# Kernel optimization log

Hardware: AMD Instinct MI355X
Metric: run time of the kernel (lower is better)

Reference implementation:

```python
"""Hybrid autoregressive decoder trunk with four interleaved token mixers.

Layer i uses token mixer (i mod 4) alone and is followed by a dense squared-ReLU MLP:
  0: chunked spatial-gating MLP (gMLP style, causal 128x128 position mixing per channel group)
  1: short gated convolution (LFM2 style, B * conv3(C * h))
  2: multi-scale causal pooling (PoolFormer style, windows 2/4/8/16 per channel group)
  3: DSA sparse attention (lightning indexer -> top-k -> gathered MLA-style latent MQA attention)
Pre-RMSNorm before every sub-layer, plain residual adds, final RMSNorm. NoPE.

Inputs: x (BATCH, SEQ, D_MODEL) float32 plus per-layer weights (leading dim = number of
layers of that mixer type). Output: (BATCH, SEQ, D_MODEL).
"""
import jax, jax.numpy as jnp
from jax import lax

D_MODEL = 1024
BATCH = 16
SEQ = 4096
DEPTH = 4

N_MIXERS = 4
EPS = 1e-6
D_FF = 4 * D_MODEL

A_CHUNK = 128
A_GROUPS = 8
A_WIDTH = D_MODEL
A_GDIM = A_WIDTH // A_GROUPS

B_WIDTH = D_MODEL
B_KSIZE = 3

C_WINDOWS = (2, 4, 8, 16)
C_GROUPS = len(C_WINDOWS)
C_GDIM = D_MODEL // C_GROUPS

D_HEADS = 16
D_LAT = 128
D_VDIM = D_MODEL // D_HEADS
D_IDX_HEADS = 8
D_IDX_DIM = 64
D_TOPK_MAX = 256
D_QBLOCK = 128
D_SPLITS = (D_HEADS * D_LAT,
            D_HEADS * D_LAT + D_LAT,
            D_HEADS * D_LAT + D_LAT + D_IDX_HEADS * D_IDX_DIM,
            D_HEADS * D_LAT + D_LAT + D_IDX_HEADS * D_IDX_DIM + D_IDX_DIM)
D_IN_COLS = D_SPLITS[-1] + D_IDX_HEADS


def _type_counts():
    return [sum(1 for i in range(DEPTH) if i % N_MIXERS == m) for m in range(N_MIXERS)]


def rmsnorm(x, g):
    xf = x.astype(jnp.float32)
    y = xf * lax.rsqrt(jnp.mean(xf * xf, axis=-1, keepdims=True) + EPS)
    return (y * g.astype(jnp.float32)).astype(x.dtype)


def mixer_chunked_sgu(h, w_in, v_g, w_s, b_s, w_out):
    bsz, L, _ = h.shape
    z = jax.nn.gelu(h @ w_in)
    u, v = jnp.split(z, 2, axis=-1)
    v = rmsnorm(v, v_g)
    n = L // A_CHUNK
    v = v.reshape(bsz, n, A_CHUNK, A_GROUPS, A_GDIM)
    causal = jnp.tril(jnp.ones((A_CHUNK, A_CHUNK), dtype=bool))
    ws = jnp.where(causal[None], w_s, jnp.zeros_like(w_s)).astype(v.dtype)
    s = jnp.einsum('gts,bnsgc->bntgc', ws, v) + b_s.T.astype(v.dtype)[None, None, :, :, None]
    s = s.reshape(bsz, L, A_WIDTH)
    return (u * s) @ w_out


def mixer_short_conv(h, w_in, conv_w, w_out):
    bg, cg, hv = jnp.split(h @ w_in, 3, axis=-1)
    z = cg * hv
    y = lax.conv_general_dilated(z, conv_w.astype(z.dtype), window_strides=(1,),
                                 padding=[(B_KSIZE - 1, 0)],
                                 dimension_numbers=('NWC', 'WIO', 'NWC'),
                                 feature_group_count=B_WIDTH)
    return (bg * y) @ w_out


def mixer_multiscale_pool(h, w_in, w_grp, scale):
    bsz, L, _ = h.shape
    z = h @ w_in
    zf = z.astype(jnp.float32).reshape(bsz, L, C_GROUPS, C_GDIM)
    cs = jnp.cumsum(zf, axis=1)
    cs = jnp.concatenate([jnp.zeros_like(cs[:, :1]), cs], axis=1)
    t = jnp.arange(L)
    pooled = []
    for g, w in enumerate(C_WINDOWS):
        lo = jnp.maximum(t + 1 - w, 0)
        seg = cs[:, 1:, g] - cs[:, lo, g]
        cnt = (t + 1 - lo).astype(jnp.float32)
        pooled.append(seg / cnt[None, :, None])
    pooled = jnp.stack(pooled, axis=2) - zf
    y = jnp.einsum('blgc,gcd->blgd', pooled.astype(z.dtype), w_grp)
    return y.reshape(bsz, L, D_MODEL) * scale


def mixer_dsa(h, w_in, kv_g, w_uv, w_out):
    bsz, L, _ = h.shape
    topk = min(D_TOPK_MAX, L // 4)
    q, c, qi, ki, wi = jnp.split(h @ w_in, list(D_SPLITS), axis=-1)
    q = q.reshape(bsz, L, D_HEADS, D_LAT)
    c = rmsnorm(c, kv_g)
    qi = qi.reshape(bsz, L, D_IDX_HEADS, D_IDX_DIM)
    wi = wi * (D_IDX_HEADS ** -0.5 * D_IDX_DIM ** -0.5)
    n_blk = L // D_QBLOCK
    key_pos = jnp.arange(L)

    def to_blocks(a):
        return a.reshape(bsz, n_blk, D_QBLOCK, *a.shape[2:]).swapaxes(0, 1)

    def block(args):
        qb, qib, wib, blk = args
        qpos = blk * D_QBLOCK + jnp.arange(D_QBLOCK)
        logits = jnp.einsum('bthd,bsd->bths', qib, ki)
        score = jnp.einsum('bths,bth->bts', jax.nn.relu(logits).astype(jnp.float32),
                           wib.astype(jnp.float32))
        causal = key_pos[None, :] <= qpos[:, None]
        score = jnp.where(causal[None], score, -jnp.inf)
        _, idx = lax.top_k(score, topk)
        kv_sel = jax.vmap(lambda cb, ib: cb[ib])(c, idx)
        valid = idx <= qpos[None, :, None]
        att = jnp.einsum('bthd,btkd->bthk', qb, kv_sel).astype(jnp.float32) * (D_LAT ** -0.5)
        att = jnp.where(valid[:, :, None, :], att, -jnp.inf)
        p = jax.nn.softmax(att, axis=-1).astype(c.dtype)
        return jnp.einsum('bthk,btkd->bthd', p, kv_sel)

    o = lax.map(block, (to_blocks(q), to_blocks(qi), to_blocks(wi), jnp.arange(n_blk)))
    o = o.swapaxes(0, 1).reshape(bsz, L, D_HEADS, D_LAT)
    o = jnp.einsum('blhc,hcv->blhv', o, w_uv).reshape(bsz, L, D_HEADS * D_VDIM)
    return o @ w_out


def channel_mlp(h, w1, w2):
    a = jax.nn.relu(h @ w1)
    return (a * a) @ w2


def setup_inputs(seed: int = 0) -> dict:
    key = jax.random.key(seed)
    ks = iter(jax.random.split(key, 32))
    nA, nB, nC, nD = _type_counts()
    f32 = jnp.float32

    def nrm(shape, scale):
        return jax.random.normal(next(ks), shape, f32) * scale

    def gain(shape):
        return 1.0 + 0.02 * jax.random.normal(next(ks), shape, f32)

    return {
        "x": jax.random.normal(next(ks), (BATCH, SEQ, D_MODEL), f32),
        "norm_mix_g": gain((DEPTH, D_MODEL)),
        "norm_mlp_g": gain((DEPTH, D_MODEL)),
        "final_g": gain((D_MODEL,)),
        "a_w_in": nrm((nA, D_MODEL, 2 * A_WIDTH), D_MODEL ** -0.5),
        "a_v_g": gain((nA, A_WIDTH)),
        "a_w_s": nrm((nA, A_GROUPS, A_CHUNK, A_CHUNK), A_CHUNK ** -0.5),
        "a_b_s": gain((nA, A_GROUPS, A_CHUNK)),
        "a_w_out": nrm((nA, A_WIDTH, D_MODEL), A_WIDTH ** -0.5),
        "b_w_in": nrm((nB, D_MODEL, 3 * B_WIDTH), D_MODEL ** -0.5),
        "b_conv_w": nrm((nB, B_KSIZE, 1, B_WIDTH), B_KSIZE ** -0.5),
        "b_w_out": nrm((nB, B_WIDTH, D_MODEL), B_WIDTH ** -0.5),
        "c_w_in": nrm((nC, D_MODEL, D_MODEL), D_MODEL ** -0.5),
        "c_w_grp": nrm((nC, C_GROUPS, C_GDIM, C_GDIM), C_GDIM ** -0.5),
        "c_scale": gain((nC, D_MODEL)),
        "d_w_in": nrm((nD, D_MODEL, D_IN_COLS), D_MODEL ** -0.5),
        "d_kv_g": gain((nD, D_LAT)),
        "d_w_uv": nrm((nD, D_HEADS, D_LAT, D_VDIM), D_LAT ** -0.5),
        "d_w_out": nrm((nD, D_HEADS * D_VDIM, D_MODEL), (D_HEADS * D_VDIM) ** -0.5),
        "mlp_w1": nrm((DEPTH, D_MODEL, D_FF), D_MODEL ** -0.5),
        "mlp_w2": nrm((DEPTH, D_FF, D_MODEL), D_FF ** -0.5),
    }


def reference(x, norm_mix_g, norm_mlp_g, final_g, a_w_in, a_v_g, a_w_s, a_b_s, a_w_out,
              b_w_in, b_conv_w, b_w_out, c_w_in, c_w_grp, c_scale,
              d_w_in, d_kv_g, d_w_uv, d_w_out, mlp_w1, mlp_w2):
    for i in range(DEPTH):
        m, j = i % N_MIXERS, i // N_MIXERS
        h = rmsnorm(x, norm_mix_g[i])
        if m == 0:
            y = mixer_chunked_sgu(h, a_w_in[j], a_v_g[j], a_w_s[j], a_b_s[j], a_w_out[j])
        elif m == 1:
            y = mixer_short_conv(h, b_w_in[j], b_conv_w[j], b_w_out[j])
        elif m == 2:
            y = mixer_multiscale_pool(h, c_w_in[j], c_w_grp[j], c_scale[j])
        else:
            y = mixer_dsa(h, d_w_in[j], d_kv_g[j], d_w_uv[j], d_w_out[j])
        x = x + y
        x = x + channel_mlp(rmsnorm(x, norm_mlp_g[i]), mlp_w1[i], mlp_w2[i])
    return rmsnorm(x, final_g)
```

## Files before the change

kernel.hip:

```cpp
#include <hip/hip_runtime.h>
#include <hip/hip_cooperative_groups.h>
#include <cstdio>
namespace cg = cooperative_groups;

#ifndef PROBE_DUP
#define PROBE_DUP 0
#endif
#ifndef PROBE_TOPK
#define PROBE_TOPK 0
#endif
#define LAS __attribute__((address_space(3)))
typedef unsigned short bf16_t;
typedef short bf16x8 __attribute__((ext_vector_type(8)));
typedef float f32x4 __attribute__((ext_vector_type(4)));
typedef float f32x2 __attribute__((ext_vector_type(2)));
typedef unsigned u32x4 __attribute__((ext_vector_type(4)));
typedef unsigned u32x2 __attribute__((ext_vector_type(2)));
typedef unsigned short u16x4 __attribute__((ext_vector_type(4)));

constexpr int MTOK = 65536, DM = 1024, SEQ = 4096;
constexpr size_t MiB = 1ull << 20;
constexpr size_t WS_XB = 0;
constexpr size_t WS_BIG = 128 * MiB;
constexpr size_t WS_CN = 640 * MiB;
// ... 2 lines not shown
constexpr size_t WS_BAR = 688 * MiB;
constexpr size_t WS_W = 692 * MiB;
constexpr size_t W_A_IN = WS_W + 0 * MiB, W_A_OUT = WS_W + 4 * MiB, W_A_S = WS_W + 6 * MiB, W_B_IN = WS_W + 7 * MiB, W_B_OUT = WS_W + 13 * MiB,
                 W_C_IN = WS_W + 15 * MiB, W_C_GRP = WS_W + 17 * MiB, W_D_IN = WS_W + 18 * MiB, W_D_COMB = WS_W + 24 * MiB, W_1 = WS_W + 28 * MiB, W_2 = WS_W + 60 * MiB;
constexpr int DSA_LD = 2816;
constexpr int LDS_BYTES = 131072 + 1024;
constexpr int NPHASE = 23;

struct Params {
    const float *x, *norm_mix_g, *norm_mlp_g, *final_g, *a_w_in, *a_v_g, *a_w_s, *a_b_s, *a_w_out, *b_w_in, *b_conv_w, *b_w_out, *c_w_in, *c_w_grp, *c_scale,
        *d_w_in, *d_kv_g, *d_w_uv, *d_w_out, *mlp_w1, *mlp_w2;
    float* out; unsigned char* ws; int ph_lo, ph_hi;
};

__device__ __forceinline__ unsigned cvt_pk_bf16(float lo, float hi) { unsigned r; asm volatile("v_cvt_pk_bf16_f32 %0, %1, %2" : "=v"(r) : "v"(lo), "v"(hi)); return r; }
__device__ __forceinline__ int opaque_tid() { int t = threadIdx.x; asm volatile("" : "+v"(t)); return t; }
__device__ __forceinline__ float bflo(unsigned w) { return __uint_as_float(w << 16); }
__device__ __forceinline__ float bfhi(unsigned w) { return __uint_as_float(w & 0xffff0000u); }
__device__ __forceinline__ float wave_sum(float v) {
#pragma unroll
    for (int o = 32; o; o >>= 1) v += __shfl_xor(v, o);
    return v;
}
__device__ __forceinline__ float sum16(const float* p) { const f32x4 a = *(const f32x4*)p, b = *(const f32x4*)(p + 4), c = *(const f32x4*)(p + 8), d = *(const f32x4*)(p + 12);
    return (((a[0] + a[1]) + (a[2] + a[3])) + ((b[0] + b[1]) + (b[2] + b[3]))) + (((c[0] + c[1]) + (c[2] + c[3])) + ((d[0] + d[1]) + (d[2] + d[3]))); }
__device__ __forceinline__ float xrow16_max(float x) {
    auto s = __builtin_amdgcn_permlane16_swap(__float_as_uint(x), __float_as_uint(x), false, false);
    x = fmaxf(__uint_as_float(s[0]), __uint_as_float(s[1]));
    auto t = __builtin_amdgcn_permlane32_swap(__float_as_uint(x), __float_as_uint(x), false, false);
    return fmaxf(__uint_as_float(t[0]), __uint_as_float(t[1]));
}
// ... 109 lines not shown
                    for (int n = 0; n < 2; ++n) {
                        const u32x2 xw = xo[m][bj][n]; const f32x4 a = acc[ai][bj][m][n];
                        const float v0 = bflo(xw.x) + a[0], v1 = bfhi(xw.x) + a[1], v2 = bflo(xw.y) + a[2], v3 = bfhi(xw.y) + a[3];
                        u32x2 w; w.x = cvt_pk_bf16(v0, v1); w.y = cvt_pk_bf16(v2, v3); *(u32x2*)(xb + off + bj * HALF + n * 16) = w;
                        sq += (v0 * v0 + v1 * v1) + (v2 * v2 + v3 * v3);
                    }
                sq = xrow16_sum(sq);
                if (fq == 0) ss_out[(size_t)row * 16 + u.pn * 4 + wc] = sq;
            }
            asm volatile("" ::: "memory");
        }
    }
};

template <class Epi>
__device__ __forceinline__ void gemm_phase(LAS unsigned char* lds, const Gemm g, const StaticOrder& S, const Epi& E) {
    const int tid = opaque_tid(), wid = __builtin_amdgcn_readfirstlane(tid >> 6), lane = tid & 63, wr = wid >> 2, wc = wid & 3, fr = lane & 15, fq = lane >> 4;
    const int K = g.K, nt = K / BK, lda = g.lda;
    unsigned voffA[2], voffB[2];
#pragma unroll
    for (int i = 0; i < 2; ++i) { int R, C; stage_rc(tid * 16 + i * 8192, R, C); const int Rb = Epi::PERM ? ((R & ~31) + perm32(R & 31)) : R;
        voffA[i] = (unsigned)(R * lda + C) * 2u; voffB[i] = (unsigned)(Rb * K + C) * 2u; }
    const size_t kstep = (size_t)(BK * 2);
    const size_t hstepA = (size_t)HALF * lda * 2, hstepB = (size_t)HALF * K * 2;
    const size_t tstepA = 2 * hstepA, tstepB = 2 * hstepB;
    const unsigned ldsw = (unsigned)wid * 1024u;
    const int aoff = lds_byte(wr * 64 + fr, fq * 8), boff = lds_byte(wc * 32 + fr, fq * 8);
#define PG8_SA(b, h) (((b) * 2 + (h)) * HTB)
#define PG8_SB(b, h) ((4 + (b) * 2 + (h)) * HTB)
#define PG8_STAGE(bufoff, gbase, voff) do { _Pragma("unroll") for (int _i = 0; _i < 2; ++_i) \
        __builtin_amdgcn_global_load_lds((const unsigned*)((const char*)(gbase) + (voff)[_i]), (LAS unsigned*)(lds + (bufoff) + ldsw + _i * 8192), 16, 0, 0); } while (0)
#define PG8_LDA(dst, b, h) do { _Pragma("unroll") for (int m = 0; m < 4; ++m) _Pragma("unroll") for (int k = 0; k < 2; ++k) dst[m][k] = *(const LAS bf16x8*)(lds + PG8_SA(b, h) + aoff + m * 2048 + k * 1024); } while (0)
// ... 90 lines not shown
            if (colgain) { const f32x4 cgv = *(const f32x4*)(colgain + n);
#pragma unroll
                for (int i = 0; i < 8; ++i) v[i] *= cgv; }
        } else {
#pragma unroll
            for (int i = 0; i < 8; ++i) v[i] = (f32x4){0.f, 0.f, 0.f, 0.f};
        }
#pragma unroll
        for (int j = 0; j < 4; ++j) {
            u32x4 w; w.x = cvt_pk_bf16(v[0][j], v[1][j]); w.y = cvt_pk_bf16(v[2][j], v[3][j]); w.z = cvt_pk_bf16(v[4][j], v[5][j]); w.w = cvt_pk_bf16(v[6][j], v[7][j]);
            *(u32x4*)(Wt + (size_t)(n + j) * ldt + k0) = w;
        }
    }
}

__device__ void phase_prologue(const Params& p, LAS unsigned char* lds) {
    unsigned char* ws = p.ws;
    const int tid = opaque_tid(), lane = tid & 63, wave = tid >> 6;
    const int gw = blockIdx.x * 8 + wave, nw = gridDim.x * 8;
    const size_t gtid = (size_t)blockIdx.x * 512 + tid, gsz = (size_t)gridDim.x * 512;
    float* ss = (float*)(ws + WS_SS);
    bf16_t* xb = (bf16_t*)(ws + WS_XB);
    for (int row = blockIdx.x * 8 + wave; row < MTOK; row += gridDim.x * 8) {
        const f32x4* xr = (const f32x4*)(p.x + (size_t)row * DM); float sq = 0.f;
#pragma unroll
        for (int i = 0; i < 4; ++i) { const f32x4 v = xr[lane + 64 * i]; sq += (v[0] * v[0] + v[1] * v[1]) + (v[2] * v[2] + v[3] * v[3]);
            u32x2 w; w.x = cvt_pk_bf16(v[0], v[1]); w.y = cvt_pk_bf16(v[2], v[3]); *(u32x2*)(xb + (size_t)row * DM + (lane + 64 * i) * 4) = w; }
        sq = wave_sum(sq);
        if (lane < 16) ss[(size_t)row * 16 + lane] = lane == 0 ? sq : 0.f;
    }
    transpose_convert(gw, nw, lane, p.a_w_in, 1024, 2048, 2048, (bf16_t*)(ws + W_A_IN), 1024, p.norm_mix_g + 0 * DM, nullptr);
    transpose_convert(gw, nw, lane, p.a_w_out, 1024, 1024, 1024, (bf16_t*)(ws + W_A_OUT), 1024, nullptr, nullptr);
    transpose_convert(gw, nw, lane, p.b_w_in, 1024, 3072, 3072, (bf16_t*)(ws + W_B_IN), 1024, p.norm_mix_g + 1 * DM, nullptr);
// ... 13 lines not shown
          const int k0 = (u >> 2) * 8, n = (u & 3) * 256 + 4 * lane, h = k0 >> 7;
          const float* uv = p.d_w_uv + (size_t)k0 * 64; const float* wo = p.d_w_out + (size_t)h * 64 * 1024 + n;
          f32x4 a[8];
#pragma unroll
          for (int i = 0; i < 8; ++i) a[i] = (f32x4){0.f, 0.f, 0.f, 0.f};
#pragma unroll 4
          for (int v = 0; v < 64; ++v) { const f32x4 w4 = *(const f32x4*)(wo + (size_t)v * 1024);
#pragma unroll
              for (int i = 0; i < 8; ++i) a[i] += w4 * uv[i * 64 + v]; }
#pragma unroll
          for (int j = 0; j < 4; ++j) {
              u32x4 w; w.x = cvt_pk_bf16(a[0][j], a[1][j]); w.y = cvt_pk_bf16(a[2][j], a[3][j]); w.z = cvt_pk_bf16(a[4][j], a[5][j]); w.w = cvt_pk_bf16(a[6][j], a[7][j]);
              *(u32x4*)(wc + (size_t)(n + j) * 2048 + k0) = w; } } }
}

__device__ void phase_sgu(const Params& p, LAS unsigned char* lds) {
    unsigned char* ws = p.ws;
    const int tid = opaque_tid(), lane = tid & 63, wave = __builtin_amdgcn_readfirstlane(tid >> 6), g4 = lane >> 4, l15 = lane & 15, q = l15 >> 2, pp = lane & 3;
    const bf16_t* z = (const bf16_t*)(ws + WS_BIG); bf16_t* us = (bf16_t*)(ws + WS_BIG + 256 * MiB);
    const float* ssv = (const float*)(ws + WS_SS) + (size_t)9 * MTOK * 16; const bf16_t* wsm = (const bf16_t*)(ws + W_A_S);
    const unsigned ldsbase = (unsigned)(size_t)(unsigned char*)lds;
    for (int unit = blockIdx.x; unit < 4096; unit += gridDim.x) {
        const int g = unit & 7, chunk = unit >> 3; const size_t row0 = (size_t)chunk * 128;
#pragma unroll
        for (int i = 0; i < 4; ++i) {
            const int e = tid + 512 * i, r = e >> 4, ch = e & 15;
            const u32x4 raw = *(const u32x4*)(z + (row0 + r) * 2048 + 1024 + g * 128 + ch * 8);
            const float rs = rsqrtf(sum16(ssv + (row0 + r) * 16) * (1.0f / 1024.0f) + 1e-6f);
            const f32x4 g0 = *(const f32x4*)(p.a_v_g + g * 128 + ch * 8), g1 = *(const f32x4*)(p.a_v_g + g * 128 + ch * 8 + 4);
            u32x4 o;
            o.x = cvt_pk_bf16(bflo(raw.x) * rs * g0[0], bfhi(raw.x) * rs * g0[1]); o.y = cvt_pk_bf16(bflo(raw.y) * rs * g0[2], bfhi(raw.y) * rs * g0[3]);
            o.z = cvt_pk_bf16(bflo(raw.z) * rs * g1[0], bfhi(raw.z) * rs * g1[1]); o.w = cvt_pk_bf16(bflo(raw.w) * rs * g1[2], bfhi(raw.w) * rs * g1[3]);
            *(LAS u32x4*)(lds + (r >> 5) * 8192 + off_b(r & 31, ch)) = o;
// ... 18 lines not shown
                tr_read8(ad, Av);
#pragma unroll
                for (int i = 0; i < 4; ++i) acc[4 * cb + i] = __builtin_amdgcn_mfma_f32_16x16x32_bf16(Av[i], Bw, acc[4 * cb + i], 0, 0, 0);
            }
        }
#pragma unroll
        for (int ct = 0; ct < 8; ++ct) {
            const u32x2 uu = uu8[ct];
            u32x2 o; o.x = cvt_pk_bf16(bflo(uu.x) * (acc[ct][0] + bias), bfhi(uu.x) * (acc[ct][1] + bias)); o.y = cvt_pk_bf16(bflo(uu.y) * (acc[ct][2] + bias), bfhi(uu.y) * (acc[ct][3] + bias));
            *(u32x2*)(us + rowg * 1024 + g * 128 + 16 * ct + 4 * g4) = o;
        }
        __syncthreads();
    }
}

__device__ void phase_conv(const Params& p) {
    unsigned char* ws = p.ws; const bf16_t* bch = (const bf16_t*)(ws + WS_BIG); bf16_t* gated = (bf16_t*)(ws + WS_BIG + 384 * MiB);
    const size_t gtid = (size_t)blockIdx.x * 512 + opaque_tid(), gsz = (size_t)gridDim.x * 512;
    for (size_t it = gtid; it < (size_t)4096 * 128; it += gsz) {
        const int ch = (int)(it & 127) * 8, rb = (int)(it >> 7); const int r0 = rb * 16;
        float w0[8], w1[8], w2[8], zm2[8], zm1[8];
#pragma unroll
        for (int j = 0; j < 8; ++j) { w0[j] = p.b_conv_w[ch + j]; w1[j] = p.b_conv_w[1024 + ch + j]; w2[j] = p.b_conv_w[2048 + ch + j]; zm2[j] = 0.f; zm1[j] = 0.f; }
        const int tpos0 = r0 & (SEQ - 1);
        for (int d = 2; d >= 1; --d) {
            if (tpos0 - d >= 0) {
                const bf16_t* rp = bch + (size_t)(r0 - d) * 3072; const u32x4 c = *(const u32x4*)(rp + 1024 + ch), h = *(const u32x4*)(rp + 2048 + ch);
                float zz[8] = {bflo(c.x) * bflo(h.x), bfhi(c.x) * bfhi(h.x), bflo(c.y) * bflo(h.y), bfhi(c.y) * bfhi(h.y), bflo(c.z) * bflo(h.z), bfhi(c.z) * bfhi(h.z), bflo(c.w) * bflo(h.w), bfhi(c.w) * bfhi(h.w)};
#pragma unroll
                for (int j = 0; j < 8; ++j) { if (d == 2) zm2[j] = zz[j]; else zm1[j] = zz[j]; }
            }
        }
        for (int r = r0; r < r0 + 16; ++r) {
            const bf16_t* rp = bch + (size_t)r * 3072; const u32x4 b = *(const u32x4*)(rp + ch), c = *(const u32x4*)(rp + 1024 + ch), h = *(const u32x4*)(rp + 2048 + ch);
            float zz[8] = {bflo(c.x) * bflo(h.x), bfhi(c.x) * bfhi(h.x), bflo(c.y) * bflo(h.y), bfhi(c.y) * bfhi(h.y), bflo(c.z) * bflo(h.z), bfhi(c.z) * bfhi(h.z), bflo(c.w) * bflo(h.w), bfhi(c.w) * bfhi(h.w)};
            float bb[8] = {bflo(b.x), bfhi(b.x), bflo(b.y), bfhi(b.y), bflo(b.z), bfhi(b.z), bflo(b.w), bfhi(b.w)};
            float o[8];
#pragma unroll
            for (int j = 0; j < 8; ++j) { o[j] = bb[j] * (w0[j] * zm2[j] + w1[j] * zm1[j] + w2[j] * zz[j]); zm2[j] = zm1[j]; zm1[j] = zz[j]; }
            u32x4 w; w.x = cvt_pk_bf16(o[0], o[1]); w.y = cvt_pk_bf16(o[2], o[3]); w.z = cvt_pk_bf16(o[4], o[5]); w.w = cvt_pk_bf16(o[6], o[7]);
            *(u32x4*)(gated + (size_t)r * 1024 + ch) = w;
        }
    }
}

__device__ __forceinline__ void ld8(const bf16_t* ptr, float (&f)[8]) {
    const u32x4 v = *(const u32x4*)ptr; f[0] = bflo(v.x); f[1] = bfhi(v.x); f[2] = bflo(v.y); f[3] = bfhi(v.y); f[4] = bflo(v.z); f[5] = bfhi(v.z); f[6] = bflo(v.w); f[7] = bfhi(v.w);
}
__device__ void phase_pool(const Params& p) {
    unsigned char* ws = p.ws; const bf16_t* z = (const bf16_t*)(ws + WS_BIG); bf16_t* pooled = (bf16_t*)(ws + WS_BIG + 128 * MiB);
    const size_t gtid = (size_t)blockIdx.x * 512 + opaque_tid(), gsz = (size_t)gridDim.x * 512;
    for (size_t it = gtid; it < (size_t)2048 * 128; it += gsz) {
        const int lane = (int)(it & 63), wv = (int)(it >> 6), chunk = (wv & 3) * 32 + (lane & 31), rb = (wv >> 2) * 2 + (lane >> 5);
        const int ch = chunk * 8, w = 2 << (ch >> 8), r0 = rb * 32;
        float S[8];
#pragma unroll
        for (int j = 0; j < 8; ++j) S[j] = 0.f;
        const int tpos0 = r0 & (SEQ - 1);
        for (int d = 1; d <= w; ++d) {
            if (tpos0 - d >= 0) { float f[8]; ld8(z + (size_t)(r0 - d) * 1024 + ch, f);
#pragma unroll
                for (int j = 0; j < 8; ++j) S[j] += f[j]; }
        }
        for (int r = r0; r < r0 + 32; ++r) {
            const int tpos = r & (SEQ - 1); float f[8]; ld8(z + (size_t)r * 1024 + ch, f);
#pragma unroll
// ... 6 lines not shown
            o.z = cvt_pk_bf16(S[4] * inv - f[4], S[5] * inv - f[5]); o.w = cvt_pk_bf16(S[6] * inv - f[6], S[7] * inv - f[7]);
            *(u32x4*)(pooled + (size_t)r * 1024 + ch) = o;
        }
    }
}

__device__ __forceinline__ int cnt_ge8(const unsigned* v, unsigned cand) {
    unsigned long long m0, m1, m2, m3, m4, m5, m6, m7;
    asm("v_cmp_le_u32_e64 %0, %8, %9\n\tv_cmp_le_u32_e64 %1, %8, %10\n\tv_cmp_le_u32_e64 %2, %8, %11\n\tv_cmp_le_u32_e64 %3, %8, %12\n\t"
        "v_cmp_le_u32_e64 %4, %8, %13\n\tv_cmp_le_u32_e64 %5, %8, %14\n\tv_cmp_le_u32_e64 %6, %8, %15\n\tv_cmp_le_u32_e64 %7, %8, %16"
        : "=&s"(m0), "=&s"(m1), "=&s"(m2), "=&s"(m3), "=&s"(m4), "=&s"(m5), "=&s"(m6), "=&s"(m7)
        : "s"(cand), "v"(v[0]), "v"(v[1]), "v"(v[2]), "v"(v[3]), "v"(v[4]), "v"(v[5]), "v"(v[6]), "v"(v[7]));
    return (__builtin_popcountll(m0) + __builtin_popcountll(m1)) + (__builtin_popcountll(m2) + __builtin_popcountll(m3)) +
           (__builtin_popcountll(m4) + __builtin_popcountll(m5)) + (__builtin_popcountll(m6) + __builtin_popcountll(m7));
}
__device__ void phase_topk(const Params& p, LAS unsigned char* lds) {
    unsigned char* ws = p.ws;
    const int tid = opaque_tid(), lane = tid & 63, wave = __builtin_amdgcn_readfirstlane(tid >> 6), g4 = lane >> 4, l15 = lane & 15;
    const bf16_t* din = (const bf16_t*)(ws + WS_BIG); bf16_t* cn = (bf16_t*)(ws + WS_CN); unsigned short* idx = (unsigned short*)(ws + WS_IDX);
    LAS float* S = (LAS float*)lds;
    constexpr int SROW = 4112;
    { const float kg0 = p.d_kv_g[2 * lane], kg1 = p.d_kv_g[2 * lane + 1];
      for (int row4 = (blockIdx.x * 8 + wave) * 4; row4 < MTOK; row4 += gridDim.x * 32) {
        unsigned raw[4];
#pragma unroll
        for (int j = 0; j < 4; ++j) raw[j] = *(const unsigned*)(din + (size_t)(row4 + j) * DSA_LD + 2048 + 2 * lane);
#pragma unroll
        for (int j = 0; j < 4; ++j) { const float a = bflo(raw[j]), b = bfhi(raw[j]);
            const float sq = wave_sum(a * a + b * b); const float rs = rsqrtf(sq * (1.0f / 128.0f) + 1e-6f);
            *(unsigned*)(cn + (size_t)(row4 + j) * 128 + 2 * lane) = cvt_pk_bf16(a * rs * kg0, b * rs * kg1); }
      } }
    for (int unit = blockIdx.x; unit < 8192; unit += gridDim.x) {
        const int pi = (unit / (2 * (int)gridDim.x)) * (int)gridDim.x + (unit % (int)gridDim.x), hi = (unit / (int)gridDim.x) & 1;
        const int b = pi >> 8, cc = pi & 255, qt = hi ? 511 - cc : cc, qpos0 = qt * 8; const size_t rowq0 = (size_t)b * SEQ + qpos0;
        bf16x8 Aq[4][2]; float wv[4][4];
#pragma unroll
        for (int pr = 0; pr < 4; ++pr) {
            const int qg = pr >> 1, hh = pr & 1;
            const bf16_t* base = din + (rowq0 + 4 * qg + (l15 >> 2)) * DSA_LD + 2176 + (4 * hh + (l15 & 3)) * 64;
            Aq[pr][0] = *(const bf16x8*)(base + 8 * g4); Aq[pr][1] = *(const bf16x8*)(base + 32 + 8 * g4);
            const u32x2 wr = *(const u32x2*)(din + (rowq0 + 4 * qg + g4) * DSA_LD + 2752 + 4 * hh);
            wv[pr][0] = bflo(wr.x) * 0.04419417382f; wv[pr][1] = bfhi(wr.x) * 0.04419417382f; wv[pr][2] = bflo(wr.y) * 0.04419417382f; wv[pr][3] = bfhi(wr.y) * 0.04419417382f;
        }
        const int nkt = (qpos0 + 7) / 16 + 1;
#if PROBE_TOPK == 1
        for (int rep_ = 0; rep_ < 2; ++rep_) {
#endif
        bf16x8 B0[4], B1[4], N0[4], N1[4];
#pragma unroll
        for (int j = 0; j < 4; ++j) { const int kt = (wave + 8 * j < nkt) ? wave + 8 * j : 0;
            const bf16_t* kb = din + ((size_t)b * SEQ + 16 * kt + l15) * DSA_LD + 2688;
            B0[j] = *(const bf16x8*)(kb + 8 * g4); B1[j] = *(const bf16x8*)(kb + 32 + 8 * g4); }
        for (int kt0 = wave; kt0 < nkt; kt0 += 32) {
#pragma unroll
            for (int j = 0; j < 4; ++j) { const int kt = (kt0 + 32 + 8 * j < nkt) ? kt0 + 32 + 8 * j : 0;
                const bf16_t* kb = din + ((size_t)b * SEQ + 16 * kt + l15) * DSA_LD + 2688;
                N0[j] = *(const bf16x8*)(kb + 8 * g4); N1[j] = *(const bf16x8*)(kb + 32 + 8 * g4); }
#pragma unroll
            for (int j = 0; j < 4; ++j) {
                const int kt = kt0 + 8 * j;
                if (kt < nkt) {
#pragma unroll
                    for (int qg = 0; qg < 2; ++qg) {
                        float part = 0.f;
#pragma unroll
                        for (int hh = 0; hh < 2; ++hh) {
                            const int pr = 2 * qg + hh;
                            f32x4 c = (f32x4){0.f, 0.f, 0.f, 0.f};
                            c = __builtin_amdgcn_mfma_f32_16x16x32_bf16(Aq[pr][0], B0[j], c, 0, 0, 0);
                            c = __builtin_amdgcn_mfma_f32_16x16x32_bf16(Aq[pr][1], B1[j], c, 0, 0, 0);
                            part += (fmaxf(c[0], 0.f) * wv[pr][0] + fmaxf(c[1], 0.f) * wv[pr][1]) + (fmaxf(c[2], 0.f) * wv[pr][2] + fmaxf(c[3], 0.f) * wv[pr][3]);
                        }
                        S[(4 * qg + g4) * SROW + 16 * kt + l15] = part + 0.0f;
                    }
                }
            }
#pragma unroll
            for (int j = 0; j < 4; ++j) { B0[j] = N0[j]; B1[j] = N1[j]; }
        }
#if PROBE_TOPK == 1
        }
#endif
        __syncthreads();
#if PROBE_TOPK == 2
        for (int rep_ = 0; rep_ < 2; ++rep_)
#endif
        {
            const int qpos = qpos0 + wave, n = qpos + 1; unsigned short* out = idx + (rowq0 + wave) * 256;
            if (n <= 256) {
#pragma unroll
                for (int i = 0; i < 4; ++i) { const int j = lane + 64 * i; out[j] = (unsigned short)(j < n ? j : 0xFFFF); }
            } else {
                unsigned u[64];
                const int ni = (n + 63) >> 6;
#pragma unroll
                for (int blk = 0; blk < 8; ++blk) {
                    if (blk * 8 < ni) {
#pragma unroll
                        for (int i = blk * 8; i < blk * 8 + 8; ++i) { const int key = lane + 64 * i; unsigned bits = __float_as_uint(S[wave * SROW + key]); bits ^= (bits >> 31) ? 0xFFFFFFFFu : 0x80000000u; u[i] = key < n ? bits : 0u; }
                    } else {
#pragma unroll
                        for (int i = blk * 8; i < blk * 8 + 8; ++i) u[i] = 0u;
                    }
                }
                unsigned T = 0u;
                for (int bit = 31; bit >= 0; --bit) {
                    const unsigned cand = __builtin_amdgcn_readfirstlane(T | (1u << bit)); int cnt = 0;
#pragma unroll
                    for (int blk = 0; blk < 8; ++blk) {
                        if (blk * 8 < ni) cnt += cnt_ge8(&u[blk * 8], cand);
                    }
                    if (cnt >= 256) T = cand;
                }
                int G = 0;
#pragma unroll
                for (int i = 0; i < 64; ++i) G += __popcll(__ballot(u[i] > T));
                const int need = 256 - G; int base = 0, tie_seen = 0;
                const unsigned long long ltmask = (1ull << lane) - 1ull;
#pragma unroll
                for (int blk = 0; blk < 8; ++blk) {
                    if (blk * 8 < ni) {
// ... 2 lines not shown
                            const bool gt = u[i] > T, eq = u[i] == T;
                            const unsigned long long meq = __ballot(eq);
                            const bool sel = gt || (eq && (tie_seen + __popcll(meq & ltmask)) < need);
                            const unsigned long long msel = __ballot(sel);
                            if (sel) out[base + __popcll(msel & ltmask)] = (unsigned short)(lane + 64 * i);
                            base += __popcll(msel); tie_seen += __popcll(meq);
                        }
                    }
                }
            }
        }
        __syncthreads();
    }
}

__device__ void phase_attn(const Params& p, LAS unsigned char* lds, bool dry) {
    unsigned char* ws = p.ws;
    const int tid = opaque_tid(), lane = tid & 63, wave = __builtin_amdgcn_readfirstlane(tid >> 6), g4 = lane >> 4, l15 = lane & 15, q = l15 >> 2, pp = lane & 3;
    bf16_t* din = (bf16_t*)(ws + WS_BIG); const bf16_t* cn = (const bf16_t*)(ws + WS_CN); const unsigned short* idx = (const unsigned short*)(ws + WS_IDX);
    LAS unsigned char* wl = lds + wave * 8192; const unsigned wbase = (unsigned)(size_t)(unsigned char*)lds + wave * 8192;
    const float scale = 0.08838834764f;
    for (int Q = blockIdx.x * 8 + wave; Q < MTOK; Q += gridDim.x * 8) {
        const int b = Q >> 12, qpos = Q & (SEQ - 1); const int nvalid = qpos + 1 < 256 ? qpos + 1 : 256;
        bf16_t* qrow = din + (size_t)Q * DSA_LD;
        bf16x8 Bq[4];
#pragma unroll
        for (int s = 0; s < 4; ++s) Bq[s] = *(const bf16x8*)(qrow + l15 * 128 + 32 * s + 8 * g4);
        f32x4 O[8];
#pragma unroll
        for (int mt = 0; mt < 8; ++mt) O[mt] = (f32x4){0.f, 0.f, 0.f, 0.f};
        float mrun = -1e30f, lrun = 0.f;
        unsigned kid[16];
#pragma unroll
// ... 50 lines not shown
#pragma unroll
                        for (int s = 0; s < 4; ++s) A[tl][s] = An[tl][s];
                }
            }
        }
        lrun = xrow16_sum(lrun);
        const float inv = 1.0f / lrun;
#pragma unroll
        for (int mt = 0; mt < 8; ++mt) {
            u32x2 o; o.x = cvt_pk_bf16(O[mt][0] * inv, O[mt][1] * inv); o.y = cvt_pk_bf16(O[mt][2] * inv, O[mt][3] * inv);
            if (!dry) *(u32x2*)(qrow + l15 * 128 + 16 * mt + 4 * g4) = o;
        }
    }
}

__device__ void phase_final(const Params& p) {
    const int tid = opaque_tid(); const int lane = tid & 63, wave = tid >> 6;
    const float* ss = (const float*)(p.ws + WS_SS) + (size_t)8 * MTOK * 16; const bf16_t* xb = (const bf16_t*)(p.ws + WS_XB);
    for (int row = blockIdx.x * 8 + wave; row < MTOK; row += gridDim.x * 8) {
        const float rs = rsqrtf(sum16(ss + (size_t)row * 16) * (1.0f / 1024.0f) + 1e-6f);
        f32x4* orow = (f32x4*)(p.out + (size_t)row * DM);
#pragma unroll
        for (int i = 0; i < 4; ++i) { const f32x4 g = *(const f32x4*)(p.final_g + (lane + 64 * i) * 4); const u32x2 xw = *(const u32x2*)(xb + (size_t)row * DM + (lane + 64 * i) * 4);
            f32x4 v = (f32x4){bflo(xw.x), bfhi(xw.x), bflo(xw.y), bfhi(xw.y)}; v = v * rs * g; orow[lane + 64 * i] = v; }
    }
}

#define XB_TMO      128
#define XB_XCNT(j)  (256  + 64 * (j))
#define XB_XSUB(j)  (1280 + 64 * (j))
#define XB_XGEN(j)  (2304 + 64 * (j))
#define XB_TOP      3328
#define XB_TOPGEN   3392
#define XCD_BAR_WORDS 3456
#define XB_SPIN_CAP (1u << 20)
__device__ __forceinline__ unsigned xb_ld(unsigned* p)              { return __hip_atomic_load(p, __ATOMIC_RELAXED, __HIP_MEMORY_SCOPE_AGENT); }
__device__ __forceinline__ unsigned xb_add(unsigned* p, unsigned v) { return __hip_atomic_fetch_add(p, v, __ATOMIC_RELAXED, __HIP_MEMORY_SCOPE_AGENT); }
__device__ __forceinline__ unsigned xb_xcc_id() { return (unsigned)__builtin_amdgcn_s_getreg((3 << 11) | 20) & 0xFu; }
#define XB_SPIN(cond, bar) do { unsigned _sp = 0; while (cond) { __builtin_amdgcn_s_sleep(1); \
    if ((++_sp & 255u) == 0u) { if (xb_ld(&(bar)[XB_TMO])) break; if (_sp > XB_SPIN_CAP) { atomicAdd(&(bar)[XB_TMO], 1u); break; } } } } while (0)
struct XcdBarrier { unsigned* bar; unsigned x; volatile LAS unsigned* st; };
__device__ __forceinline__ XcdBarrier xcd_barrier_post(unsigned* bar, volatile LAS unsigned* st) {
    XcdBarrier b; b.bar = bar; b.x = xb_xcc_id(); b.st = st;
    if (threadIdx.x == 0) (void)xb_add(&bar[XB_XCNT(b.x)], 1u);
    return b;
}
__device__ __forceinline__ void xcd_barrier_complete(unsigned* bar, unsigned x, unsigned& nloc, unsigned& nx) {
    const unsigned G = gridDim.x * gridDim.y * gridDim.z;
    unsigned sum, cnt, mine, sp = 0u;
    for (;;) {
        sum = 0u; cnt = 0u; mine = 0u;
#pragma unroll
        for (unsigned j = 0; j < 16; ++j) { const unsigned c = xb_ld(&bar[XB_XCNT(j)]); sum += c; cnt += (c > 0u) ? 1u : 0u; mine = (j == x) ? c : mine; }
        if (sum == G) break;
        __builtin_amdgcn_s_sleep(1);
        if ((++sp & 255u) == 0u) { if (xb_ld(&bar[XB_TMO])) break; if (sp > XB_SPIN_CAP) { atomicAdd(&bar[XB_TMO], 1u); break; } }
    }
    nloc = mine > 0u ? mine : 1u; nx = cnt > 0u ? cnt : 1u;
}
__device__ __forceinline__ void xcd_barrier(const XcdBarrier& b) {
    asm volatile("s_waitcnt vmcnt(0)" ::: "memory");
    __syncthreads();
    if (threadIdx.x == 0) {
        unsigned* bar = b.bar;
        __builtin_amdgcn_s_waitcnt(0);
        unsigned nloc = b.st[0], nx = b.st[1];
        if (nloc == 0u) { xcd_barrier_complete(bar, b.x, nloc, nx); b.st[0] = nloc; b.st[1] = nx; }
        const unsigned old = xb_add(&bar[XB_XSUB(b.x)], 1u);
        const unsigned gen = old / nloc;
        if (old + 1u == (gen + 1u) * nloc) {
            __builtin_amdgcn_fence(__ATOMIC_RELEASE, "agent");
            asm volatile("s_waitcnt vmcnt(0)" ::: "memory");
            const unsigned og = xb_add(&bar[XB_TOP], 1u);
            const unsigned tg = og / nx;
            if (og + 1u == (tg + 1u) * nx) xb_add(&bar[XB_TOPGEN], 1u);
            else XB_SPIN(xb_ld(&bar[XB_TOPGEN]) == tg, bar);
            __builtin_amdgcn_fence(__ATOMIC_ACQUIRE, "agent");
            xb_add(&bar[XB_XGEN(b.x)], 1u);
// ... 28 lines not shown
    case 11: return mk_act(0, W_C_IN, 1024, 4);
    case 12: return mk_kind(K_POOL);
    case 13: return mk_res(WS_BIG + 128 * MiB, 1024, 512, W_C_GRP, 256, 0, 5);
    case 14: return mk_act(2, W_1 + 2 * 8 * MiB, 4096, 5);
    case 15: return mk_res(WS_BIG, 4096, 0, W_2 + 2 * 8 * MiB, 4096, 0, 6);
    case 16: return mk_act(0, W_D_IN, DSA_LD, 6);
    case 17: return mk_kind(K_TOPK);
    case 18: return mk_kind(K_ATTN);
    case 19: return mk_res(WS_BIG, DSA_LD, 0, W_D_COMB, 2048, 0, 7);
    case 20: return mk_act(2, W_1 + 3 * 8 * MiB, 4096, 7);
    case 21: return mk_res(WS_BIG, 4096, 0, W_2 + 3 * 8 * MiB, 4096, 0, 8);
    default: return mk_kind(K_FINAL);
    }
}

__device__ __forceinline__ void run_phase(int ph, const Params& p, LAS unsigned char* lds, bool dry) {
    const PhaseDesc d = phase_desc(ph);
    unsigned char* ws = p.ws; float* ss = (float*)(ws + WS_SS);
    if (d.kind == K_GACT || d.kind == K_GRES) {
        pg8::Gemm g; g.A = (const bf16_t*)(ws + d.a_off); g.Bt = (const bf16_t*)(ws + d.w_off); g.M = MTOK; g.N = d.N; g.K = d.K; g.lda = d.lda; g.apn = d.apn;
        pg8::StaticOrder S; S.init(MTOK, d.N, gridDim.x, blockIdx.x);
        if (d.kind == K_GACT) { pg8::EpiAct E; E.O = (bf16_t*)(ws + WS_BIG); E.ldc = d.ldc; E.ss_in = ss + (size_t)d.ss_idx * MTOK * 16; E.ssv = ss + (size_t)9 * MTOK * 16; E.ACT = d.act; pg8::gemm_phase(lds, g, S, E); }
        else { pg8::EpiResid E; E.xb = (bf16_t*)(ws + WS_XB); E.ss_out = ss + (size_t)d.ss_idx * MTOK * 16; pg8::gemm_phase(lds, g, S, E); }
    }
    else if (d.kind == K_PRO) phase_prologue(p, lds);
    else if (d.kind == K_SGU) phase_sgu(p, lds);
    else if (d.kind == K_CONV) phase_conv(p);
    else if (d.kind == K_POOL) phase_pool(p);
    else if (d.kind == K_TOPK) phase_topk(p, lds);
    else if (d.kind == K_ATTN) phase_attn(p, lds, dry);
    else phase_final(p);
}

__global__ void __launch_bounds__(512, 2) fwd_megakernel(Params p) {
    extern __shared__ __attribute__((aligned(16))) unsigned char lds_raw[];
    LAS unsigned char* lds = (LAS unsigned char*)lds_raw;
    volatile LAS unsigned* bst = (volatile LAS unsigned*)(lds + 131584);
    XcdBarrier xbar; xbar.bar = (unsigned*)(p.ws + WS_BAR); xbar.x = 0; xbar.st = bst;
    if (p.ph_hi - p.ph_lo > 1) {
        if (threadIdx.x == 0) { bst[0] = 0u; bst[1] = 0u; }
        __syncthreads();
        xbar = xcd_barrier_post((unsigned*)(p.ws + WS_BAR), bst);
    }
    for (int ph = p.ph_lo; ph < p.ph_hi; ++ph) {
#if PROBE_DUP
        const int reps = ((PROBE_DUP >> ph) & 1) ? 2 : 1;
        for (int r = 0; r < reps; ++r) { run_phase(ph, p, lds, r + 1 < reps); if (r + 1 < reps) cg::this_grid().sync(); }
#else
        run_phase(ph, p, lds, false);
#endif
        if (ph + 1 < p.ph_hi) { if (ph == p.ph_lo) cg::this_grid().sync(); else xcd_barrier(xbar); }
    }
}

#ifndef MK_MULTI
#define MK_MULTI 0
#endif

extern "C" void kernel_launch(void* const* d_in, const int* in_sizes, int n_in, void* d_out, int out_size, void* d_ws, size_t ws_size, hipStream_t stream) {
    static int grid = 0;
    if (grid == 0) {
        int dev = 0, cus = 0, per_cu = 0;
        hipGetDevice(&dev);
        hipDeviceGetAttribute(&cus, hipDeviceAttributeMultiprocessorCount, dev);
        if (hipFuncSetAttribute((const void*)fwd_megakernel, hipFuncAttributeMaxDynamicSharedMemorySize, LDS_BYTES) != hipSuccess) { fprintf(stderr, "hipFuncSetAttribute failed\n"); grid = -1; return; }
        if (hipOccupancyMaxActiveBlocksPerMultiprocessor(&per_cu, (const void*)fwd_megakernel, 512, LDS_BYTES) != hipSuccess || per_cu < 1) { fprintf(stderr, "occupancy query: %d\n", per_cu); per_cu = 1; }
// ... 23 lines not shown
```

Baseline: 9.347 ms.

## Widen top-k query tiles to 16 and store indexer scores as fp16

The DSA top-k phase now gives each work unit 16 query rows instead of 8, halving the unit count and sharing each key-tile load across twice as many queries. Indexer scores are stored in LDS as 16-bit half floats, so the radix select over the 512 rows of scores runs 16 bit passes instead of 32. The thread id is now built from a wave-uniform wave index plus mbcnt lane id, threaded through every phase. The fp16 scores lose precision and can change which keys are chosen when scores nearly tie, and the larger unit holds more registers (Aq and wv arrays doubled).

```diff
diff --git a/kernel.hip b/kernel.hip
--- a/kernel.hip
+++ b/kernel.hip
@@ -40,7 +40,7 @@
 };
 
 __device__ __forceinline__ unsigned cvt_pk_bf16(float lo, float hi) { unsigned r; asm volatile("v_cvt_pk_bf16_f32 %0, %1, %2" : "=v"(r) : "v"(lo), "v"(hi)); return r; }
-__device__ __forceinline__ int opaque_tid() { int t = threadIdx.x; asm volatile("" : "+v"(t)); return t; }
+__device__ __forceinline__ int opaque_tid(int wv) { int l; asm volatile("v_mbcnt_lo_u32_b32 %0, -1, 0\n\tv_mbcnt_hi_u32_b32 %0, -1, %0" : "=v"(l)); return wv * 64 + l; }
 __device__ __forceinline__ float bflo(unsigned w) { return __uint_as_float(w << 16); }
 __device__ __forceinline__ float bfhi(unsigned w) { return __uint_as_float(w & 0xffff0000u); }
 __device__ __forceinline__ float wave_sum(float v) {
@@ -180,8 +180,8 @@
 };
 
 template <class Epi>
-__device__ __forceinline__ void gemm_phase(LAS unsigned char* lds, const Gemm g, const StaticOrder& S, const Epi& E) {
-    const int tid = opaque_tid(), wid = __builtin_amdgcn_readfirstlane(tid >> 6), lane = tid & 63, wr = wid >> 2, wc = wid & 3, fr = lane & 15, fq = lane >> 4;
+__device__ __forceinline__ void gemm_phase(LAS unsigned char* lds, const Gemm g, const StaticOrder& S, const Epi& E, int wv) {
+    const int tid = opaque_tid(wv), wid = __builtin_amdgcn_readfirstlane(tid >> 6), lane = tid & 63, wr = wid >> 2, wc = wid & 3, fr = lane & 15, fq = lane >> 4;
     const int K = g.K, nt = K / BK, lda = g.lda;
     unsigned voffA[2], voffB[2];
 #pragma unroll
@@ -302,9 +302,9 @@
     }
 }
 
-__device__ void phase_prologue(const Params& p, LAS unsigned char* lds) {
+__device__ void phase_prologue(const Params& p, LAS unsigned char* lds, int wv) {
     unsigned char* ws = p.ws;
-    const int tid = opaque_tid(), lane = tid & 63, wave = tid >> 6;
+    const int tid = opaque_tid(wv), lane = tid & 63, wave = tid >> 6;
     const int gw = blockIdx.x * 8 + wave, nw = gridDim.x * 8;
     const size_t gtid = (size_t)blockIdx.x * 512 + tid, gsz = (size_t)gridDim.x * 512;
     float* ss = (float*)(ws + WS_SS);
@@ -348,9 +348,9 @@
               *(u32x4*)(wc + (size_t)(n + j) * 2048 + k0) = w; } } }
 }
 
-__device__ void phase_sgu(const Params& p, LAS unsigned char* lds) {
+__device__ void phase_sgu(const Params& p, LAS unsigned char* lds, int wv) {
     unsigned char* ws = p.ws;
-    const int tid = opaque_tid(), lane = tid & 63, wave = __builtin_amdgcn_readfirstlane(tid >> 6), g4 = lane >> 4, l15 = lane & 15, q = l15 >> 2, pp = lane & 3;
+    const int tid = opaque_tid(wv), lane = tid & 63, wave = __builtin_amdgcn_readfirstlane(tid >> 6), g4 = lane >> 4, l15 = lane & 15, q = l15 >> 2, pp = lane & 3;
     const bf16_t* z = (const bf16_t*)(ws + WS_BIG); bf16_t* us = (bf16_t*)(ws + WS_BIG + 256 * MiB);
     const float* ssv = (const float*)(ws + WS_SS) + (size_t)9 * MTOK * 16; const bf16_t* wsm = (const bf16_t*)(ws + W_A_S);
     const unsigned ldsbase = (unsigned)(size_t)(unsigned char*)lds;
@@ -399,9 +399,9 @@
     }
 }
 
-__device__ void phase_conv(const Params& p) {
+__device__ void phase_conv(const Params& p, int wv) {
     unsigned char* ws = p.ws; const bf16_t* bch = (const bf16_t*)(ws + WS_BIG); bf16_t* gated = (bf16_t*)(ws + WS_BIG + 384 * MiB);
-    const size_t gtid = (size_t)blockIdx.x * 512 + opaque_tid(), gsz = (size_t)gridDim.x * 512;
+    const size_t gtid = (size_t)blockIdx.x * 512 + opaque_tid(wv), gsz = (size_t)gridDim.x * 512;
     for (size_t it = gtid; it < (size_t)4096 * 128; it += gsz) {
         const int ch = (int)(it & 127) * 8, rb = (int)(it >> 7); const int r0 = rb * 16;
         float w0[8], w1[8], w2[8], zm2[8], zm1[8];
@@ -432,9 +432,9 @@
 __device__ __forceinline__ void ld8(const bf16_t* ptr, float (&f)[8]) {
     const u32x4 v = *(const u32x4*)ptr; f[0] = bflo(v.x); f[1] = bfhi(v.x); f[2] = bflo(v.y); f[3] = bfhi(v.y); f[4] = bflo(v.z); f[5] = bfhi(v.z); f[6] = bflo(v.w); f[7] = bfhi(v.w);
 }
-__device__ void phase_pool(const Params& p) {
+__device__ void phase_pool(const Params& p, int wv) {
     unsigned char* ws = p.ws; const bf16_t* z = (const bf16_t*)(ws + WS_BIG); bf16_t* pooled = (bf16_t*)(ws + WS_BIG + 128 * MiB);
-    const size_t gtid = (size_t)blockIdx.x * 512 + opaque_tid(), gsz = (size_t)gridDim.x * 512;
+    const size_t gtid = (size_t)blockIdx.x * 512 + opaque_tid(wv), gsz = (size_t)gridDim.x * 512;
     for (size_t it = gtid; it < (size_t)2048 * 128; it += gsz) {
         const int lane = (int)(it & 63), wv = (int)(it >> 6), chunk = (wv & 3) * 32 + (lane & 31), rb = (wv >> 2) * 2 + (lane >> 5);
         const int ch = chunk * 8, w = 2 << (ch >> 8), r0 = rb * 32;
@@ -471,11 +471,11 @@
     return (__builtin_popcountll(m0) + __builtin_popcountll(m1)) + (__builtin_popcountll(m2) + __builtin_popcountll(m3)) +
            (__builtin_popcountll(m4) + __builtin_popcountll(m5)) + (__builtin_popcountll(m6) + __builtin_popcountll(m7));
 }
-__device__ void phase_topk(const Params& p, LAS unsigned char* lds) {
+__device__ void phase_topk(const Params& p, LAS unsigned char* lds, int wv) {
     unsigned char* ws = p.ws;
-    const int tid = opaque_tid(), lane = tid & 63, wave = __builtin_amdgcn_readfirstlane(tid >> 6), g4 = lane >> 4, l15 = lane & 15;
+    const int tid = opaque_tid(wv), lane = tid & 63, wave = __builtin_amdgcn_readfirstlane(tid >> 6), g4 = lane >> 4, l15 = lane & 15;
     const bf16_t* din = (const bf16_t*)(ws + WS_BIG); bf16_t* cn = (bf16_t*)(ws + WS_CN); unsigned short* idx = (unsigned short*)(ws + WS_IDX);
-    LAS float* S = (LAS float*)lds;
+    LAS unsigned short* S16 = (LAS unsigned short*)lds;
     constexpr int SROW = 4112;
     { const float kg0 = p.d_kv_g[2 * lane], kg1 = p.d_kv_g[2 * lane + 1];
       for (int row4 = (blockIdx.x * 8 + wave) * 4; row4 < MTOK; row4 += gridDim.x * 32) {
@@ -487,22 +487,20 @@
             const float sq = wave_sum(a * a + b * b); const float rs = rsqrtf(sq * (1.0f / 128.0f) + 1e-6f);
             *(unsigned*)(cn + (size_t)(row4 + j) * 128 + 2 * lane) = cvt_pk_bf16(a * rs * kg0, b * rs * kg1); }
       } }
-    for (int unit = blockIdx.x; unit < 8192; unit += gridDim.x) {
+    for (int unit = blockIdx.x; unit < 4096; unit += gridDim.x) {
         const int pi = (unit / (2 * (int)gridDim.x)) * (int)gridDim.x + (unit % (int)gridDim.x), hi = (unit / (int)gridDim.x) & 1;
-        const int b = pi >> 8, cc = pi & 255, qt = hi ? 511 - cc : cc, qpos0 = qt * 8; const size_t rowq0 = (size_t)b * SEQ + qpos0;
-        bf16x8 Aq[4][2]; float wv[4][4];
-#pragma unroll
-        for (int pr = 0; pr < 4; ++pr) {
+        const int b = pi >> 7, cc = pi & 127, qt = hi ? 255 - cc : cc, qpos0 = qt * 16; const size_t rowq0 = (size_t)b * SEQ + qpos0;
+        bf16x8 Aq[8][2]; float wv[8][4];
+#pragma unroll
+        for (int pr = 0; pr < 8; ++pr) {
             const int qg = pr >> 1, hh = pr & 1;
             const bf16_t* base = din + (rowq0 + 4 * qg + (l15 >> 2)) * DSA_LD + 2176 + (4 * hh + (l15 & 3)) * 64;
             Aq[pr][0] = *(const bf16x8*)(base + 8 * g4); Aq[pr][1] = *(const bf16x8*)(base + 32 + 8 * g4);
             const u32x2 wr = *(const u32x2*)(din + (rowq0 + 4 * qg + g4) * DSA_LD + 2752 + 4 * hh);
             wv[pr][0] = bflo(wr.x) * 0.04419417382f; wv[pr][1] = bfhi(wr.x) * 0.04419417382f; wv[pr][2] = bflo(wr.y) * 0.04419417382f; wv[pr][3] = bfhi(wr.y) * 0.04419417382f;
         }
-        const int nkt = (qpos0 + 7) / 16 + 1;
-#if PROBE_TOPK == 1
-        for (int rep_ = 0; rep_ < 2; ++rep_) {
-#endif
+        const int nkt = (qpos0 + 15) / 16 + 1;
+        {
         bf16x8 B0[4], B1[4], N0[4], N1[4];
 #pragma unroll
         for (int j = 0; j < 4; ++j) { const int kt = (wave + 8 * j < nkt) ? wave + 8 * j : 0;
@@ -518,7 +516,7 @@
                 const int kt = kt0 + 8 * j;
                 if (kt < nkt) {
 #pragma unroll
-                    for (int qg = 0; qg < 2; ++qg) {
+                    for (int qg = 0; qg < 4; ++qg) {
                         float part = 0.f;
 #pragma unroll
                         for (int hh = 0; hh < 2; ++hh) {
@@ -528,22 +526,19 @@
                             c = __builtin_amdgcn_mfma_f32_16x16x32_bf16(Aq[pr][1], B1[j], c, 0, 0, 0);
                             part += (fmaxf(c[0], 0.f) * wv[pr][0] + fmaxf(c[1], 0.f) * wv[pr][1]) + (fmaxf(c[2], 0.f) * wv[pr][2] + fmaxf(c[3], 0.f) * wv[pr][3]);
                         }
-                        S[(4 * qg + g4) * SROW + 16 * kt + l15] = part + 0.0f;
+                        const _Float16 hsc = (_Float16)(part + 0.0f);
+                        S16[(4 * qg + g4) * SROW + 16 * kt + l15] = __builtin_bit_cast(unsigned short, hsc);
                     }
                 }
             }
 #pragma unroll
             for (int j = 0; j < 4; ++j) { B0[j] = N0[j]; B1[j] = N1[j]; }
         }
-#if PROBE_TOPK == 1
-        }
-#endif
+        }
         __syncthreads();
-#if PROBE_TOPK == 2
-        for (int rep_ = 0; rep_ < 2; ++rep_)
-#endif
-        {
-            const int qpos = qpos0 + wave, n = qpos + 1; unsigned short* out = idx + (rowq0 + wave) * 256;
+        for (int qi2 = 0; qi2 < 2; ++qi2) {
+            const int ql = wave + 8 * qi2;
+            const int qpos = qpos0 + ql, n = qpos + 1; unsigned short* out = idx + (rowq0 + ql) * 256;
             if (n <= 256) {
 #pragma unroll
                 for (int i = 0; i < 4; ++i) { const int j = lane + 64 * i; out[j] = (unsigned short)(j < n ? j : 0xFFFF); }
@@ -554,14 +549,14 @@
                 for (int blk = 0; blk < 8; ++blk) {
                     if (blk * 8 < ni) {
 #pragma unroll
-                        for (int i = blk * 8; i < blk * 8 + 8; ++i) { const int key = lane + 64 * i; unsigned bits = __float_as_uint(S[wave * SROW + key]); bits ^= (bits >> 31) ? 0xFFFFFFFFu : 0x80000000u; u[i] = key < n ? bits : 0u; }
+                        for (int i = blk * 8; i < blk * 8 + 8; ++i) { const int key = lane + 64 * i; unsigned bits = S16[ql * SROW + key]; bits ^= (bits & 0x8000u) ? 0xFFFFu : 0x8000u; u[i] = key < n ? bits : 0u; }
                     } else {
 #pragma unroll
                         for (int i = blk * 8; i < blk * 8 + 8; ++i) u[i] = 0u;
                     }
                 }
                 unsigned T = 0u;
-                for (int bit = 31; bit >= 0; --bit) {
+                for (int bit = 15; bit >= 0; --bit) {
                     const unsigned cand = __builtin_amdgcn_readfirstlane(T | (1u << bit)); int cnt = 0;
 #pragma unroll
                     for (int blk = 0; blk < 8; ++blk) {
@@ -594,9 +589,9 @@
     }
 }
 
-__device__ void phase_attn(const Params& p, LAS unsigned char* lds, bool dry) {
+__device__ void phase_attn(const Params& p, LAS unsigned char* lds, bool dry, int wv) {
     unsigned char* ws = p.ws;
-    const int tid = opaque_tid(), lane = tid & 63, wave = __builtin_amdgcn_readfirstlane(tid >> 6), g4 = lane >> 4, l15 = lane & 15, q = l15 >> 2, pp = lane & 3;
+    const int tid = opaque_tid(wv), lane = tid & 63, wave = __builtin_amdgcn_readfirstlane(tid >> 6), g4 = lane >> 4, l15 = lane & 15, q = l15 >> 2, pp = lane & 3;
     bf16_t* din = (bf16_t*)(ws + WS_BIG); const bf16_t* cn = (const bf16_t*)(ws + WS_CN); const unsigned short* idx = (const unsigned short*)(ws + WS_IDX);
     LAS unsigned char* wl = lds + wave * 8192; const unsigned wbase = (unsigned)(size_t)(unsigned char*)lds + wave * 8192;
     const float scale = 0.08838834764f;
@@ -677,8 +672,8 @@
     }
 }
 
-__device__ void phase_final(const Params& p) {
-    const int tid = opaque_tid(); const int lane = tid & 63, wave = tid >> 6;
+__device__ void phase_final(const Params& p, int wv) {
+    const int tid = opaque_tid(wv); const int lane = tid & 63, wave = tid >> 6;
     const float* ss = (const float*)(p.ws + WS_SS) + (size_t)8 * MTOK * 16; const bf16_t* xb = (const bf16_t*)(p.ws + WS_XB);
     for (int row = blockIdx.x * 8 + wave; row < MTOK; row += gridDim.x * 8) {
         const float rs = rsqrtf(sum16(ss + (size_t)row * 16) * (1.0f / 1024.0f) + 1e-6f);
@@ -703,9 +698,9 @@
 #define XB_SPIN(cond, bar) do { unsigned _sp = 0; while (cond) { __builtin_amdgcn_s_sleep(1); \
     if ((++_sp & 255u) == 0u) { if (xb_ld(&(bar)[XB_TMO])) break; if (_sp > XB_SPIN_CAP) { atomicAdd(&(bar)[XB_TMO], 1u); break; } } } } while (0)
 struct XcdBarrier { unsigned* bar; unsigned x; volatile LAS unsigned* st; };
-__device__ __forceinline__ XcdBarrier xcd_barrier_post(unsigned* bar, volatile LAS unsigned* st) {
+__device__ __forceinline__ XcdBarrier xcd_barrier_post(unsigned* bar, volatile LAS unsigned* st, bool is_t0) {
     XcdBarrier b; b.bar = bar; b.x = xb_xcc_id(); b.st = st;
-    if (threadIdx.x == 0) (void)xb_add(&bar[XB_XCNT(b.x)], 1u);
+    if (is_t0) (void)xb_add(&bar[XB_XCNT(b.x)], 1u);
     return b;
 }
 __device__ __forceinline__ void xcd_barrier_complete(unsigned* bar, unsigned x, unsigned& nloc, unsigned& nx) {
@@ -721,10 +716,10 @@
     }
     nloc = mine > 0u ? mine : 1u; nx = cnt > 0u ? cnt : 1u;
 }
-__device__ __forceinline__ void xcd_barrier(const XcdBarrier& b) {
+__device__ __forceinline__ void xcd_barrier(const XcdBarrier& b, bool is_t0) {
     asm volatile("s_waitcnt vmcnt(0)" ::: "memory");
     __syncthreads();
-    if (threadIdx.x == 0) {
+    if (is_t0) {
         unsigned* bar = b.bar;
         __builtin_amdgcn_s_waitcnt(0);
         unsigned nloc = b.st[0], nx = b.st[1];
@@ -783,42 +778,43 @@
     }
 }
 
-__device__ __forceinline__ void run_phase(int ph, const Params& p, LAS unsigned char* lds, bool dry) {
+__device__ __forceinline__ void run_phase(int ph, const Params& p, LAS unsigned char* lds, bool dry, int wv) {
     const PhaseDesc d = phase_desc(ph);
     unsigned char* ws = p.ws; float* ss = (float*)(ws + WS_SS);
     if (d.kind == K_GACT || d.kind == K_GRES) {
         pg8::Gemm g; g.A = (const bf16_t*)(ws + d.a_off); g.Bt = (const bf16_t*)(ws + d.w_off); g.M = MTOK; g.N = d.N; g.K = d.K; g.lda = d.lda; g.apn = d.apn;
         pg8::StaticOrder S; S.init(MTOK, d.N, gridDim.x, blockIdx.x);
-        if (d.kind == K_GACT) { pg8::EpiAct E; E.O = (bf16_t*)(ws + WS_BIG); E.ldc = d.ldc; E.ss_in = ss + (size_t)d.ss_idx * MTOK * 16; E.ssv = ss + (size_t)9 * MTOK * 16; E.ACT = d.act; pg8::gemm_phase(lds, g, S, E); }
-        else { pg8::EpiResid E; E.xb = (bf16_t*)(ws + WS_XB); E.ss_out = ss + (size_t)d.ss_idx * MTOK * 16; pg8::gemm_phase(lds, g, S, E); }
-    }
-    else if (d.kind == K_PRO) phase_prologue(p, lds);
-    else if (d.kind == K_SGU) phase_sgu(p, lds);
-    else if (d.kind == K_CONV) phase_conv(p);
-    else if (d.kind == K_POOL) phase_pool(p);
-    else if (d.kind == K_TOPK) phase_topk(p, lds);
-    else if (d.kind == K_ATTN) phase_attn(p, lds, dry);
-    else phase_final(p);
+        if (d.kind == K_GACT) { pg8::EpiAct E; E.O = (bf16_t*)(ws + WS_BIG); E.ldc = d.ldc; E.ss_in = ss + (size_t)d.ss_idx * MTOK * 16; E.ssv = ss + (size_t)9 * MTOK * 16; E.ACT = d.act; pg8::gemm_phase(lds, g, S, E, wv); }
+        else { pg8::EpiResid E; E.xb = (bf16_t*)(ws + WS_XB); E.ss_out = ss + (size_t)d.ss_idx * MTOK * 16; pg8::gemm_phase(lds, g, S, E, wv); }
+    }
+    else if (d.kind == K_PRO) phase_prologue(p, lds, wv);
+    else if (d.kind == K_SGU) phase_sgu(p, lds, wv);
+    else if (d.kind == K_CONV) phase_conv(p, wv);
+    else if (d.kind == K_POOL) phase_pool(p, wv);
+    else if (d.kind == K_TOPK) phase_topk(p, lds, wv);
+    else if (d.kind == K_ATTN) phase_attn(p, lds, dry, wv);
+    else phase_final(p, wv);
 }
 
 __global__ void __launch_bounds__(512, 2) fwd_megakernel(Params p) {
     extern __shared__ __attribute__((aligned(16))) unsigned char lds_raw[];
     LAS unsigned char* lds = (LAS unsigned char*)lds_raw;
+    const int wv = __builtin_amdgcn_readfirstlane((int)threadIdx.x >> 6);
     volatile LAS unsigned* bst = (volatile LAS unsigned*)(lds + 131584);
     XcdBarrier xbar; xbar.bar = (unsigned*)(p.ws + WS_BAR); xbar.x = 0; xbar.st = bst;
     if (p.ph_hi - p.ph_lo > 1) {
         if (threadIdx.x == 0) { bst[0] = 0u; bst[1] = 0u; }
         __syncthreads();
-        xbar = xcd_barrier_post((unsigned*)(p.ws + WS_BAR), bst);
+        xbar = xcd_barrier_post((unsigned*)(p.ws + WS_BAR), bst, threadIdx.x == 0);
     }
     for (int ph = p.ph_lo; ph < p.ph_hi; ++ph) {
 #if PROBE_DUP
         const int reps = ((PROBE_DUP >> ph) & 1) ? 2 : 1;
-        for (int r = 0; r < reps; ++r) { run_phase(ph, p, lds, r + 1 < reps); if (r + 1 < reps) cg::this_grid().sync(); }
+        for (int r = 0; r < reps; ++r) { run_phase(ph, p, lds, r + 1 < reps, wv); if (r + 1 < reps) cg::this_grid().sync(); }
 #else
-        run_phase(ph, p, lds, false);
+        run_phase(ph, p, lds, false, wv);
 #endif
-        if (ph + 1 < p.ph_hi) { if (ph == p.ph_lo) cg::this_grid().sync(); else xcd_barrier(xbar); }
+        if (ph + 1 < p.ph_hi) { if (ph == p.ph_lo) cg::this_grid().sync(); else xcd_barrier(xbar, opaque_tid(wv) == 0); }
     }
 }
 
```

Result: faster. 8.930 ms (-4.5%).
